# Optimization experiments

Hardware: AMD Instinct MI355X
Metric: run time of the kernel (lower is better)

The kernel has to match this reference:

```python
import math
import jax
import jax.numpy as jnp
from jax import lax

D_MODEL = 1024
BATCH = 4
SEQ = 4096
DEPTH = 2

MEM_LEN = 256
EPS = 1e-6

MLA_HEADS = 4
MLA_Q_RANK = 256
MLA_KV_RANK = 128
MLA_NOPE = 128
MLA_ROPE = 64
MLA_V = 128
MLA_QK = MLA_NOPE + MLA_ROPE
ROPE_THETA = 10000.0
Q_BLOCK = 128

HG_HEADS = 4
HG_DK = 128
HG_DV = 128
HG_KW = HG_HEADS * HG_DK
HG_VW = HG_HEADS * HG_DV
HG_CHUNK = 64

S5_WIDTH = 512
S5_GROUP = 16
S5_GROUPS = S5_WIDTH // S5_GROUP
S5_STATE = 64

RW_HEADS = 8
RW_HEAD = 64
RW_WIDTH = RW_HEADS * RW_HEAD
RW_DECAY_LORA = 64
RW_AAA_LORA = 64
RW_GATE_LORA = 128
RW_MV_LORA = 32
RW_GN_EPS = 64e-5
RW_COLS = 3 * RW_WIDTH + RW_DECAY_LORA + RW_AAA_LORA + RW_GATE_LORA

N_BRANCH = 4
BRANCH_WIDTH = 512

X_HEADS = 4
X_HEAD_DIM = D_MODEL // X_HEADS

D_FF = 2816
CONV_W = 3

COL_SIZES = (MLA_Q_RANK, MLA_KV_RANK, MLA_ROPE,
             HG_KW, HG_KW, HG_VW, HG_VW,
             S5_WIDTH,
             RW_COLS,
             N_BRANCH * D_MODEL)
P_IN = MLA_Q_RANK + MLA_KV_RANK + MLA_ROPE + 2 * HG_KW + 2 * HG_VW + S5_WIDTH + RW_COLS + N_BRANCH * D_MODEL
RW_SIZES = (RW_WIDTH, RW_WIDTH, RW_WIDTH, RW_DECAY_LORA, RW_AAA_LORA, RW_GATE_LORA)


def split_cols(t, sizes):
    out, start = [], 0
    for n in sizes:
        out.append(t[..., start:start + n])
        start += n
    return out


def rmsnorm(x, g, eps=EPS):
    xf = x.astype(jnp.float32)
    y = xf * lax.rsqrt(jnp.mean(xf * xf, axis=-1, keepdims=True) + eps)
    return (y * g.astype(jnp.float32)).astype(x.dtype)


def rope_tables(positions):
    half = MLA_ROPE // 2
    inv_freq = ROPE_THETA ** (-jnp.arange(half, dtype=jnp.float32) / half)
    ang = positions.astype(jnp.float32)[..., None] * inv_freq
    return jnp.cos(ang), jnp.sin(ang)


def apply_rope(t, cos, sin):
    half = t.shape[-1] // 2
    t1, t2 = t[..., :half], t[..., half:]
    cos = cos.astype(t.dtype)
    sin = sin.astype(t.dtype)
    return jnp.concatenate([t1 * cos - t2 * sin, t1 * sin + t2 * cos], axis=-1)


def mla(cq, ckv, k_rope, cos, sin, q_norm, w_uq, kv_norm, w_ukv):
    B, S, _ = cq.shape
    H = MLA_HEADS
    q = (rmsnorm(cq, q_norm) @ w_uq).reshape(B, S, H, MLA_QK)
    kv = (rmsnorm(ckv, kv_norm) @ w_ukv).reshape(B, S, H, MLA_NOPE + MLA_V)
    q = jnp.concatenate([q[..., :MLA_NOPE],
                         apply_rope(q[..., MLA_NOPE:], cos[:, :, None], sin[:, :, None])], axis=-1)
    k_pe = apply_rope(k_rope, cos, sin)
    k = jnp.concatenate([kv[..., :MLA_NOPE],
                         jnp.broadcast_to(k_pe[:, :, None, :], (B, S, H, MLA_ROPE))], axis=-1)
    v = kv[..., MLA_NOPE:]
    q, k, v = (t.transpose(0, 2, 1, 3) for t in (q, k, v))
    nb = S // Q_BLOCK
    q_blocks = q.reshape(B, H, nb, Q_BLOCK, MLA_QK).transpose(2, 0, 1, 3, 4)
    k_pos = jnp.arange(S)
    scale = MLA_QK ** -0.5

    def one_block(args):
        qb, i = args
        s = jnp.einsum('bhqd,bhkd->bhqk', qb, k).astype(jnp.float32) * scale
        q_pos = i * Q_BLOCK + jnp.arange(Q_BLOCK)
        s = jnp.where(k_pos[None, :] <= q_pos[:, None], s, -jnp.inf)
        p = jax.nn.softmax(s, axis=-1).astype(v.dtype)
        return jnp.einsum('bhqk,bhkd->bhqd', p, v)

    o = lax.map(one_block, (q_blocks, jnp.arange(nb)))
    return o.transpose(1, 0, 3, 2, 4).reshape(B, S, H * MLA_V)


def hgrn2(qc, fc, ic, gc, lb, o_norm):
    B, S, _ = qc.shape
    H, C = HG_HEADS, HG_CHUNK
    f = lb + (1.0 - lb) * jax.nn.sigmoid(fc.astype(jnp.float32))
    logf = jnp.log(f)
    k = 1.0 - f

    def chunks(t, d):
        return t.astype(jnp.float32).reshape(B, S // C, C, H, d).transpose(1, 0, 3, 2, 4)

    xs = (chunks(qc, HG_DK), chunks(k, HG_DK), chunks(ic, HG_DV), chunks(logf, HG_DK))
    causal = jnp.tril(jnp.ones((C, C), dtype=bool))

    def step(state, inp):
        q, kk, v, lf = inp
        b = jnp.cumsum(lf, axis=2)
        diff = jnp.where(causal[:, :, None], b[:, :, :, None, :] - b[:, :, None, :, :], -jnp.inf)
        att = jnp.einsum('bhtk,bhsk,bhtsk->bhts', q, kk, jnp.exp(diff))
        o = (jnp.einsum('bhts,bhsv->bhtv', att, v)
             + jnp.einsum('bhtk,bhkv->bhtv', q * jnp.exp(b), state))
        b_last = b[:, :, -1:, :]
        state = (state * jnp.exp(b_last)[:, :, 0, :, None]
                 + jnp.einsum('bhsk,bhsv->bhkv', kk * jnp.exp(b_last - b), v))
        return state, o

    s0 = jnp.zeros((B, H, HG_DK, HG_DV), jnp.float32)
    _, o = lax.scan(step, s0, xs)
    o = o.transpose(1, 0, 3, 2, 4).reshape(B, S, H, HG_DV)
    o = o * lax.rsqrt(jnp.mean(o * o, axis=-1, keepdims=True) + EPS) * o_norm.astype(jnp.float32).reshape(H, HG_DV)
    o = o.reshape(B, S, HG_VW) * jax.nn.sigmoid(gc.astype(jnp.float32))
    return o.astype(qc.dtype)


def s5(u, A_re, A_im, log_step, B_re, B_im, C_re, C_im, D, w_glu, b_glu):
    Bn, S, _ = u.shape
    G, N = S5_GROUPS, S5_STATE
    f32 = jnp.float32
    uf = u.astype(f32).reshape(Bn, S, G, S5_GROUP)
    a_re = jnp.minimum(A_re.astype(f32), -1e-4)
    a_im = A_im.astype(f32)
    dt = jnp.exp(log_step.astype(f32))[:, None]
    mag = jnp.exp(dt * a_re)
    ab_re = mag * jnp.cos(dt * a_im)
    ab_im = mag * jnp.sin(dt * a_im)
    den = a_re * a_re + a_im * a_im
    z_re = ((ab_re - 1.0) * a_re + ab_im * a_im) / den
    z_im = (ab_im * a_re - (ab_re - 1.0) * a_im) / den
    Br, Bi = B_re.astype(f32), B_im.astype(f32)
    bb_re = z_re[..., None] * Br - z_im[..., None] * Bi
    bb_im = z_re[..., None] * Bi + z_im[..., None] * Br
    bu_re = jnp.einsum('bsgc,gnc->bsgn', uf, bb_re)
    bu_im = jnp.einsum('bsgc,gnc->bsgn', uf, bb_im)
    a_re_s = jnp.broadcast_to(ab_re[None, None], (Bn, S, G, N))
    a_im_s = jnp.broadcast_to(ab_im[None, None], (Bn, S, G, N))

    def combine(e1, e2):
        a1r, a1i, b1r, b1i = e1
        a2r, a2i, b2r, b2i = e2
        return (a2r * a1r - a2i * a1i,
                a2r * a1i + a2i * a1r,
                a2r * b1r - a2i * b1i + b2r,
                a2r * b1i + a2i * b1r + b2i)

    _, _, x_re, x_im = lax.associative_scan(combine, (a_re_s, a_im_s, bu_re, bu_im), axis=1)
    y = (jnp.einsum('bsgn,gcn->bsgc', x_re, C_re.astype(f32))
         - jnp.einsum('bsgn,gcn->bsgc', x_im, C_im.astype(f32)))
    y = y.reshape(Bn, S, S5_WIDTH) + D.astype(f32) * u.astype(f32)
    z = jax.nn.gelu(y)
    out = z * jax.nn.sigmoid(z @ w_glu.astype(f32) + b_glu.astype(f32))
    return out.astype(u.dtype)


def token_shift_mix(t, mu):
    prev = jnp.pad(t, ((0, 0), (1, 0), (0, 0)))[:, :-1]
    return t + (prev - t) * mu


def rwkv7(m, h, v_first, vres, w0, w_up, a0, a_up, g_up, k_k, k_a, r_k, ln_w, ln_b):
    B, S, _ = m.shape
    f32 = jnp.float32
    r, k, v, wd, ad, gd = split_cols(m, RW_SIZES)
    w_log = -jax.nn.softplus(-(w0 + jnp.tanh(wd) @ w_up)) - 0.5
    decay = jnp.exp(-jnp.exp(w_log.astype(f32)))
    a = jax.nn.sigmoid(a0 + ad @ a_up)
    g = jax.nn.sigmoid(gd) @ g_up
    if vres is not None:
        v_down, v_up, v_bias = vres
        v = v + (v_first - v) * jax.nn.sigmoid(v_bias + (h @ v_down) @ v_up)
    v_out = v

    def heads(t):
        return t.astype(f32).reshape(B, S, RW_HEADS, RW_HEAD)

    kk = heads(k * k_k)
    kk = kk * lax.rsqrt(jnp.sum(kk * kk, axis=-1, keepdims=True) + 1e-12)
    a_h = heads(a)
    k_a_h = k_a.astype(f32).reshape(RW_HEADS, RW_HEAD)
    k_h = heads(k) * (1.0 + (a_h - 1.0) * k_a_h)
    r_h, v_h, w_h = heads(r), heads(v), heads(decay)

    def step(st, inp):
        r_t, k_t, v_t, w_t, kk_t, a_t = inp
        sa = jnp.einsum('bhvk,bhk->bhv', st, -kk_t)
        st = (st * w_t[:, :, None, :] + sa[..., None] * (kk_t * a_t)[:, :, None, :]
              + v_t[..., None] * k_t[:, :, None, :])
        return st, jnp.einsum('bhvk,bhk->bhv', st, r_t)

    xs = tuple(t.transpose(1, 0, 2, 3) for t in (r_h, k_h, v_h, w_h, kk, a_h))
    s0 = jnp.zeros((B, RW_HEADS, RW_HEAD, RW_HEAD), f32)
    _, y = lax.scan(step, s0, xs)
    y = y.transpose(1, 0, 2, 3)
    mu = jnp.mean(y, axis=-1, keepdims=True)
    var = jnp.mean((y - mu) ** 2, axis=-1, keepdims=True)
    y = ((y - mu) * lax.rsqrt(var + RW_GN_EPS)).reshape(B, S, RW_WIDTH) * ln_w.astype(f32) + ln_b.astype(f32)
    bonus = jnp.sum(r_h * k_h * r_k.astype(f32), axis=-1, keepdims=True) * v_h
    y = (y + bonus.reshape(B, S, RW_WIDTH)) * g.astype(f32)
    return y.astype(m.dtype), v_out


def cross_attn(hq, hm, w_q, w_kv, w_o):
    B, S, D = hq.shape
    M = hm.shape[1]
    q = (hq @ w_q).reshape(B, S, X_HEADS, X_HEAD_DIM)
    kv = (hm @ w_kv).reshape(B, M, 2, X_HEADS, X_HEAD_DIM)
    k, v = kv[:, :, 0], kv[:, :, 1]
    s = jnp.einsum('bshd,bmhd->bhsm', q, k).astype(jnp.float32) * (X_HEAD_DIM ** -0.5)
    p = jax.nn.softmax(s, axis=-1).astype(v.dtype)
    o = jnp.einsum('bhsm,bmhd->bshd', p, v).reshape(B, S, D)
    return o @ w_o


def conv_ffn(h, w_gate_up, conv_w, conv_b, w_down):
    gu = h @ w_gate_up
    gate, up = gu[..., :D_FF], gu[..., D_FF:]
    gate = lax.conv_general_dilated(gate, conv_w[:, None, :].astype(gate.dtype), window_strides=(1,),
                                    padding=[(CONV_W - 1, 0)], dimension_numbers=('NWC', 'WIO', 'NWC'),
                                    feature_group_count=D_FF) + conv_b
# ... rest of the reference not shown
```

## Files before the change

### kernel.hip

```cpp
#include <hip/hip_runtime.h>
#include <hip/hip_cooperative_groups.h>
#include <cstdio>
#include <cstdint>
namespace cg = cooperative_groups;

typedef unsigned short bf16_t;
using bf16x8 = __attribute__((ext_vector_type(8))) short;
using s16x4 = __attribute__((ext_vector_type(4))) short;
using f32x4 = __attribute__((ext_vector_type(4))) float;
using f32x16 = __attribute__((ext_vector_type(16))) float;
using u32x4 = __attribute__((ext_vector_type(4))) unsigned;
#define DI __device__ __forceinline__

constexpr int T_ALL = 16384, SEQ = 4096, DM = 1024, TH = 8192;
constexpr int P_IN = 8896, GATE_OFF = 4800;
constexpr int PLD = 4864;
constexpr int PC_HG = 512, PC_S5 = 2560, PC_RW = 3072;
constexpr int D_FF = 2816;

constexpr size_t al256(size_t x) { return (x + 255) & ~(size_t)255; }
constexpr size_t OFF_WIN = 0;
constexpr size_t OFF_WQ = OFF_WIN + al256((size_t)P_IN * 1024 * 2);
constexpr size_t OFF_WBR = OFF_WQ + al256((size_t)768 * 256 * 2);
constexpr size_t OFF_WOUT = OFF_WBR + al256((size_t)4 * 1024 * 512 * 2);
constexpr size_t OFF_WGLU = OFF_WOUT + al256((size_t)1024 * 1024 * 2);
constexpr size_t OFF_WWUP = OFF_WGLU + al256((size_t)512 * 512 * 2);
constexpr size_t OFF_WAUP = OFF_WWUP + al256((size_t)512 * 64 * 2);
constexpr size_t OFF_WGUP = OFF_WAUP + al256((size_t)512 * 64 * 2);
constexpr size_t OFF_WV = OFF_WGUP + al256((size_t)512 * 128 * 2);
constexpr size_t OFF_WXKV = OFF_WV + al256((size_t)512 * 1024 * 2);
constexpr size_t OFF_S5AB = OFF_WXKV + al256((size_t)2048 * 1024 * 2);
constexpr size_t OFF_S5BB = OFF_S5AB + al256((size_t)32 * 64 * 2 * 4);
constexpr size_t OFF_H = OFF_S5BB + al256((size_t)32 * 64 * 32 * 4);
constexpr size_t OFF_VFIRST = OFF_H + al256((size_t)T_ALL * 1024 * 2);
constexpr size_t OFF_KX = OFF_VFIRST + al256((size_t)T_ALL * 512 * 2);
constexpr size_t OFF_VXT = OFF_KX + al256((size_t)16 * 256 * 256 * 2);
constexpr size_t OFF_HM = OFF_VXT + al256((size_t)16 * 256 * 256 * 2);
constexpr size_t OFF_COS = OFF_HM + al256((size_t)1024 * 1024 * 2);
constexpr size_t OFF_SIN = OFF_COS + al256((size_t)TH * 32 * 4);
constexpr size_t OFF_BAR = OFF_SIN + al256((size_t)TH * 32 * 4);
constexpr size_t OFF_REG = OFF_BAR + 16384;
constexpr size_t R_P = OFF_REG;
constexpr size_t R_CQN = R_P + al256((size_t)TH * PLD * 2);
constexpr size_t R_QP = R_CQN + (size_t)TH * 256 * 2;
constexpr size_t R_KVLAT = R_QP + al256((size_t)TH * 768 * 2);
constexpr size_t R_VT = R_KVLAT + al256((size_t)TH * 192 * 2);
constexpr size_t R_RKV = R_VT + al256((size_t)2 * 128 * 4096 * 2);
constexpr size_t R_ALORA = R_RKV + al256((size_t)TH * 1536 * 2);
constexpr size_t R_YRW = R_ALORA + al256((size_t)TH * 256 * 2);
constexpr size_t R_ZS5 = R_YRW + al256((size_t)TH * 512 * 4);
constexpr size_t R_OHG = R_ZS5 + al256((size_t)TH * 512 * 2);
constexpr size_t R_END1 = R_OHG + al256((size_t)TH * 512 * 2);
constexpr size_t R_YBR = R_CQN;
constexpr size_t R_WXQ = OFF_REG;
constexpr size_t R_WXO = R_WXQ + al256((size_t)1024 * 1024 * 2);
constexpr size_t R_WGU = R_WXO + al256((size_t)1024 * 1024 * 2);
constexpr size_t R_WDOWN = R_WGU + al256((size_t)5632 * 1024 * 2);
constexpr size_t R_QX = R_WDOWN + al256((size_t)1024 * 2816 * 2);
constexpr size_t R_OX = R_QX + al256((size_t)T_ALL * 1024 * 2);
constexpr size_t R_GU = R_QX;
constexpr size_t R_END2 = R_GU + al256((size_t)TH * 5632 * 2);
constexpr size_t WS_NEED = (R_END1 > R_END2 ? R_END1 : R_END2);

constexpr int SMEM_BYTES = 73728;

struct Params {
  const float* in[51];
  const int* pos;
  float* out;
  char* ws;
};

DI bf16_t f2bf(float x) { unsigned u = __float_as_uint(x); u += 0x7fffu + ((u >> 16) & 1u); return (bf16_t)(u >> 16); }
DI float bf2f(bf16_t b) { return __uint_as_float(((unsigned)b) << 16); }
DI unsigned pack2(float a, float b) { return (unsigned)f2bf(a) | ((unsigned)f2bf(b) << 16); }
DI float bflo(unsigned u) { return __uint_as_float(u << 16); }
DI float bfhi(unsigned u) { return __uint_as_float(u & 0xffff0000u); }
DI float sigm(float x) { return __builtin_amdgcn_rcpf(1.f + __expf(-x)); }
template <int CTRL> DI float dppf(float v) {
  return __builtin_bit_cast(float, __builtin_amdgcn_update_dpp(0, __builtin_bit_cast(int, v), CTRL, 0xf, 0xf, false));
}
DI float red8(float v) { v += dppf<0xB1>(v); v += dppf<0x4E>(v); v += dppf<0x141>(v); return v; }
DI float red16(float v) { v = red8(v); v += dppf<0x140>(v); return v; }
DI int TID() { int t = threadIdx.x; asm volatile("" : "+v"(t)); return t; }
#define PHASE_IDS const int tid = TID(); const int lane = tid & 63, wave = tid >> 6; (void)lane; (void)wave;
DI const bf16_t* uniform_ptr(const bf16_t* p) {
  const unsigned long long v = (unsigned long long)p;
  const unsigned lo = __builtin_amdgcn_readfirstlane((unsigned)v), hi = __builtin_amdgcn_readfirstlane((unsigned)(v >> 32));
  return (const bf16_t*)(((unsigned long long)hi << 32) | lo);
}
DI float wave_sum(float v) { for (int o = 32; o > 0; o >>= 1) v += __shfl_xor(v, o); return v; }


#define XB_TMO      128
#define XB_XCNT(j)  (256  + 64 * (j))
#define XB_XSUB(j)  (1280 + 64 * (j))
#define XB_XGEN(j)  (2304 + 64 * (j))
#define XB_TOP      3328
#define XB_TOPGEN   3392
#define XCD_BAR_WORDS 3456
#define XB_SPIN_CAP (1u << 22)
#define LAS __attribute__((address_space(3)))
DI unsigned xb_ld(unsigned* p) { return __hip_atomic_load(p, __ATOMIC_RELAXED, __HIP_MEMORY_SCOPE_AGENT); }
DI unsigned xb_add(unsigned* p, unsigned v) { return __hip_atomic_fetch_add(p, v, __ATOMIC_RELAXED, __HIP_MEMORY_SCOPE_AGENT); }
DI unsigned xb_xcc_id() { return (unsigned)__builtin_amdgcn_s_getreg((3 << 11) | 20) & 0xFu; }
#define XB_SPIN(cond, bar) do { unsigned _sp = 0; while (cond) { __builtin_amdgcn_s_sleep(1); \
    if ((++_sp & 255u) == 0u) { if (xb_ld(&(bar)[XB_TMO])) break; if (_sp > XB_SPIN_CAP) { atomicAdd(&(bar)[XB_TMO], 1u); break; } } } } while (0)
struct XcdBarrier { unsigned* bar; unsigned x; volatile LAS unsigned* st; };
DI XcdBarrier xcd_barrier_post(unsigned* bar, volatile LAS unsigned* st) {
  XcdBarrier b; b.bar = bar; b.x = xb_xcc_id(); b.st = st;
  if (threadIdx.x == 0) (void)xb_add(&bar[XB_XCNT(b.x)], 1u);
  return b;
}
DI void xcd_barrier_complete(unsigned* bar, unsigned x, unsigned& nloc, unsigned& nx) {
  const unsigned G = gridDim.x * gridDim.y * gridDim.z;
  unsigned sum, cnt, mine, sp = 0u;
  for (;;) {
    sum = 0u; cnt = 0u; mine = 0u;
#pragma unroll
    for (unsigned j = 0; j < 16; ++j) { const unsigned c = xb_ld(&bar[XB_XCNT(j)]); sum += c; cnt += (c > 0u) ? 1u : 0u; mine = (j == x) ? c : mine; }
    if (sum == G) break;
    __builtin_amdgcn_s_sleep(1);
    if ((++sp & 255u) == 0u) { if (xb_ld(&bar[XB_TMO])) break; if (sp > XB_SPIN_CAP) { atomicAdd(&bar[XB_TMO], 1u); break; } }
  }
  nloc = mine > 0u ? mine : 1u; nx = cnt > 0u ? cnt : 1u;
}
DI void xcd_barrier(const XcdBarrier& b) {
  asm volatile("s_waitcnt vmcnt(0)" ::: "memory");
// ... 337 lines not shown
    float ps = 0.f;
#pragma unroll
    for (int kb = 0; kb < 2; ++kb)
#pragma unroll
      for (int i = 0; i < 16; ++i) { const float pv = __builtin_amdgcn_exp2f(st[kb][i] - mnew); st[kb][i] = pv; ps += pv; }
    ps += __shfl_xor(ps, 32);
    lrun = lrun * alpha + ps;
    mrun = mnew;
#pragma unroll
    for (int d = 0; d < 4; ++d)
#pragma unroll
      for (int i = 0; i < 16; ++i) ot[d][i] *= alpha;
#pragma unroll
    for (int kb = 0; kb < 2; ++kb)
#pragma unroll
      for (int s2 = 0; s2 < 2; ++s2) {
        unsigned pk[4];
#pragma unroll
        for (int e = 0; e < 4; ++e) pk[e] = pack2(st[kb][8 * s2 + 2 * e], st[kb][8 * s2 + 2 * e + 1]);
        const bf16x8 pb = __builtin_bit_cast(bf16x8, uint4{pk[0], pk[1], pk[2], pk[3]});
#pragma unroll
        for (int d = 0; d < 4; ++d) {
          const bf16_t* vp = Vs + (d * 32 + ql) * 72 + kb * 32 + s2 * 16 + hh * 4;
          const s16x4 lo = *(const s16x4*)vp;
          const s16x4 hi = *(const s16x4*)(vp + 8);
          const bf16x8 av = __builtin_shufflevector(lo, hi, 0, 1, 2, 3, 4, 5, 6, 7);
          ot[d] = __builtin_amdgcn_mfma_f32_32x32x16_bf16(av, pb, ot[d], 0, 0, 0);
        }
      }
    __builtin_amdgcn_sched_barrier(0);
    __syncthreads();
    ATT_LAND();
    __syncthreads();
  }
#undef ATT_ISSUE
#undef ATT_LAND
#undef GLOADS
  const float inv = 1.f / lrun;
#pragma unroll
  for (int d = 0; d < 4; ++d)
#pragma unroll
    for (int g4 = 0; g4 < 4; ++g4) {
      uint2 o; o.x = pack2(ot[d][4 * g4] * inv, ot[d][4 * g4 + 1] * inv); o.y = pack2(ot[d][4 * g4 + 2] * inv, ot[d][4 * g4 + 3] * inv);
      *(uint2*)(out + (size_t)qrow * ldo + d * 32 + 8 * g4 + 4 * hh) = o;
    }
}

DI void rwkv_scan_unit(const Params& p, int l, int u, char* smem) {
  const int tid = TID();
  const int bl = u >> 5, hd = (u >> 2) & 7, rg = u & 3;
  const int kq = tid & 15, g16 = tid >> 4;
  const bf16_t* RKV = (const bf16_t*)(p.ws + R_RKV) + (size_t)bl * SEQ * 1536;
  const bf16_t* Pm = (const bf16_t*)(p.ws + R_P) + (size_t)bl * SEQ * PLD;
  float* Y = (float*)(p.ws + R_YRW) + (size_t)bl * SEQ * 512;
  float* sm = (float*)smem;
  constexpr int BUFF = 5 * 1024 + 256 + 32;
  const int kc = hd * 64 + kq * 4;
  const float4 kk_w = *(const float4*)(p.in[27] + l * 512 + kc);
  const float4 ka_w = *(const float4*)(p.in[28] + l * 512 + kc);
  float S0 = 0.f, S1 = 0.f, S2 = 0.f, S3 = 0.f;
  uint2 g_r, g_k, g_w, g_a; bf16_t g_v;
  auto gload = [&](int c) {
    const int tok = c * 16 + g16;
    g_r = *(const uint2*)(RKV + (size_t)tok * 1536 + kc);
    g_k = *(const uint2*)(RKV + (size_t)tok * 1536 + 512 + kc);
    g_v = RKV[(size_t)tok * 1536 + 1024 + hd * 64 + rg * 16 + kq];
    g_w = *(const uint2*)(Pm + (size_t)tok * PLD + PC_RW + kc);
    g_a = *(const uint2*)(Pm + (size_t)tok * PLD + PC_RW + 512 + kc);
  };
  auto derive = [&](int buf) {
    float* b = sm + buf * BUFF;
    const float r[4] = {bflo(g_r.x), bfhi(g_r.x), bflo(g_r.y), bfhi(g_r.y)};
    const float k[4] = {bflo(g_k.x), bfhi(g_k.x), bflo(g_k.y), bfhi(g_k.y)};
    const float w[4] = {bflo(g_w.x), bfhi(g_w.x), bflo(g_w.y), bfhi(g_w.y)};
    const float a[4] = {bflo(g_a.x), bfhi(g_a.x), bflo(g_a.y), bfhi(g_a.y)};
    const float kkw[4] = {kk_w.x, kk_w.y, kk_w.z, kk_w.w};
    const float kaw[4] = {ka_w.x, ka_w.y, ka_w.z, ka_w.w};
    float kk[4], ss = 0.f;
#pragma unroll
    for (int e = 0; e < 4; ++e) { kk[e] = k[e] * kkw[e]; ss += kk[e] * kk[e]; }
    ss = red16(ss);
    const float rn = rsqrtf(ss + 1e-12f);
    float dwr[4], dw[4], dk[4], dn[4], db[4];
    float br = 0.f, khr = 0.f;
#pragma unroll
    for (int e = 0; e < 4; ++e) {
      dw[e] = __expf(-0.6065306597126334f * sigm(w[e]));
      const float kn = kk[e] * rn;
      dn[e] = -kn; db[e] = kn * a[e];
      dk[e] = k[e] * (1.f + (a[e] - 1.f) * kaw[e]);
      dwr[e] = dw[e] * r[e];
      br += db[e] * r[e]; khr += dk[e] * r[e];
    }
    br = red16(br); khr = red16(khr);
#pragma unroll
    for (int e = 0; e < 4; ++e) dwr[e] += dn[e] * br;
    *(float4*)(b + 0 * 1024 + g16 * 64 + kq * 4) = float4{dwr[0], dwr[1], dwr[2], dwr[3]};
    *(float4*)(b + 1 * 1024 + g16 * 64 + kq * 4) = float4{dw[0], dw[1], dw[2], dw[3]};
    *(float4*)(b + 2 * 1024 + g16 * 64 + kq * 4) = float4{dk[0], dk[1], dk[2], dk[3]};
    *(float4*)(b + 3 * 1024 + g16 * 64 + kq * 4) = float4{dn[0], dn[1], dn[2], dn[3]};
    *(float4*)(b + 4 * 1024 + g16 * 64 + kq * 4) = float4{db[0], db[1], db[2], db[3]};
    b[5 * 1024 + g16 * 16 + kq] = bf2f(g_v);
    if (kq == 0) b[5 * 1024 + 256 + g16] = khr;
  };
  __syncthreads();
  gload(0); derive(0);
  __syncthreads();
  constexpr int NC = SEQ / 16;
  for (int c = 0; c < NC; ++c) {
    if (c + 1 < NC) gload(c + 1);
    const float* b = sm + (c & 1) * BUFF;
    float ysel = 0.f;
    float4 nk = *(const float4*)(b + 3 * 1024 + kq * 4);
    float4 w = *(const float4*)(b + 1 * 1024 + kq * 4);
    float4 bb = *(const float4*)(b + 4 * 1024 + kq * 4);
    float4 kh = *(const float4*)(b + 2 * 1024 + kq * 4);
    float4 wr = *(const float4*)(b + 0 * 1024 + kq * 4);
    float v = b[5 * 1024 + g16];
    float khrs = b[5 * 1024 + 256];
#pragma unroll
    for (int t = 0; t < 16; ++t) {
      float4 nk2, w2, bb2, kh2, wr2; float v2, khrs2;
      if (t < 15) {
        nk2 = *(const float4*)(b + 3 * 1024 + (t + 1) * 64 + kq * 4);
        w2 = *(const float4*)(b + 1 * 1024 + (t + 1) * 64 + kq * 4);
        bb2 = *(const float4*)(b + 4 * 1024 + (t + 1) * 64 + kq * 4);
        kh2 = *(const float4*)(b + 2 * 1024 + (t + 1) * 64 + kq * 4);
        wr2 = *(const float4*)(b + 0 * 1024 + (t + 1) * 64 + kq * 4);
        v2 = b[5 * 1024 + (t + 1) * 16 + g16];
        khrs2 = b[5 * 1024 + 256 + t + 1];
      }
      float sa = S0 * nk.x + S1 * nk.y + S2 * nk.z + S3 * nk.w;
      float yy = S0 * wr.x + S1 * wr.y + S2 * wr.z + S3 * wr.w;
      sa = red16(sa);
      yy = red16(yy);
      S0 = S0 * w.x + sa * bb.x + v * kh.x;
      S1 = S1 * w.y + sa * bb.y + v * kh.y;
      S2 = S2 * w.z + sa * bb.z + v * kh.z;
      S3 = S3 * w.w + sa * bb.w + v * kh.w;
      yy += v * khrs;
      ysel = (kq == t) ? yy : ysel;
      if (t < 15) { nk = nk2; w = w2; bb = bb2; kh = kh2; wr = wr2; v = v2; khrs = khrs2; }
    }
    Y[(size_t)(c * 16 + kq) * 512 + hd * 64 + rg * 16 + g16] = ysel;
    if (c + 1 < NC) derive((c + 1) & 1);
    __syncthreads();
  }
}

DI void hgrn_scan_unit(const Params& p, int l, int u, char* smem) {
  const int tid = TID();
  const int bl = u >> 5, hd = (u >> 3) & 3, vg = u & 7;
  const int kq = tid & 15, g16 = tid >> 4;
  const bf16_t* Pm = (const bf16_t*)(p.ws + R_P) + (size_t)bl * SEQ * PLD;
  bf16_t* Og = (bf16_t*)(p.ws + R_OHG) + (size_t)bl * SEQ * 512;
  float* sm = (float*)smem;
  constexpr int BUFF = 2 * 2048 + 256 + 16;
  const int kc = hd * 128 + kq * 8;
  float lb[8];
#pragma unroll
  for (int e = 0; e < 8; ++e) {
    if (l == 0) lb[e] = 0.f;
    else { const float x0 = p.in[9][kc + e], x1 = p.in[9][512 + kc + e]; lb[e] = 1.f / (1.f + expf(x0 - x1)); }
  }
  float S[8];
#pragma unroll
  for (int e = 0; e < 8; ++e) S[e] = 0.f;
  uint4 g_q, g_f; bf16_t g_v;
  const int vcol = PC_HG + 1024 + hd * 128 + vg * 16;
  auto gload = [&](int c) {
    const int tok = c * 16 + g16;
    g_q = *(const uint4*)(Pm + (size_t)tok * PLD + PC_HG + kc);
    g_f = *(const uint4*)(Pm + (size_t)tok * PLD + PC_HG + 512 + kc);
    g_v = Pm[(size_t)tok * PLD + vcol + kq];
  };
  auto derive = [&](int buf) {
    float* b = sm + buf * BUFF;
    const unsigned qu[4] = {g_q.x, g_q.y, g_q.z, g_q.w}, fu[4] = {g_f.x, g_f.y, g_f.z, g_f.w};
    float fq[8], f[8], cs = 0.f;
#pragma unroll
    for (int e = 0; e < 8; ++e) {
      const float q = (e & 1) ? bfhi(qu[e >> 1]) : bflo(qu[e >> 1]);
      const float fx = (e & 1) ? bfhi(fu[e >> 1]) : bflo(fu[e >> 1]);
      f[e] = lb[e] + (1.f - lb[e]) * sigm(fx);
      fq[e] = f[e] * q;
      cs += (1.f - f[e]) * q;
    }
    cs = red16(cs);
    *(float4*)(b + g16 * 128 + kq * 8) = float4{fq[0], fq[1], fq[2], fq[3]};
    *(float4*)(b + g16 * 128 + kq * 8 + 4) = float4{fq[4], fq[5], fq[6], fq[7]};
    *(float4*)(b + 2048 + g16 * 128 + kq * 8) = float4{f[0], f[1], f[2], f[3]};
    *(float4*)(b + 2048 + g16 * 128 + kq * 8 + 4) = float4{f[4], f[5], f[6], f[7]};
    b[4096 + g16 * 16 + kq] = bf2f(g_v);
    if (kq == 0) b[4096 + 256 + g16] = cs;
  };
  __syncthreads();
  gload(0); derive(0);
  __syncthreads();
  constexpr int NC = SEQ / 16;
  for (int c = 0; c < NC; ++c) {
    if (c + 1 < NC) gload(c + 1);
    const float* b = sm + (c & 1) * BUFF;
    float osel = 0.f;
#pragma unroll
    for (int t = 0; t < 16; ++t) {
      const float4 q0 = *(const float4*)(b + t * 128 + kq * 8), q1 = *(const float4*)(b + t * 128 + kq * 8 + 4);
      const float4 f0 = *(const float4*)(b + 2048 + t * 128 + kq * 8), f1 = *(const float4*)(b + 2048 + t * 128 + kq * 8 + 4);
      const float v = b[4096 + t * 16 + g16];
      const float cs = b[4096 + 256 + t];
      const float fq[8] = {q0.x, q0.y, q0.z, q0.w, q1.x, q1.y, q1.z, q1.w};
      const float f[8] = {f0.x, f0.y, f0.z, f0.w, f1.x, f1.y, f1.z, f1.w};
      float o = 0.f;
#pragma unroll
      for (int e = 0; e < 8; ++e) { o += S[e] * fq[e]; S[e] = f[e] * (S[e] - v) + v; }
      o = red16(o) + v * cs;
      osel = (kq == t) ? o : osel;
    }
    Og[(size_t)(c * 16 + kq) * 512 + hd * 128 + vg * 16 + g16] = f2bf(osel);
    if (c + 1 < NC) derive((c + 1) & 1);
    __syncthreads();
  }
}

DI void s5_scan_unit(const Params& p, int l, int u, char* smem) {
  const int tid = TID(), lane = tid & 63, wave = tid >> 6;
  const int idx = u * 4 + wave, bl = idx >> 5, g = idx & 31;
  const bf16_t* Pm = (const bf16_t*)(p.ws + R_P) + (size_t)bl * SEQ * PLD + PC_S5 + g * 16;
  bf16_t* Z = (bf16_t*)(p.ws + R_ZS5) + (size_t)bl * SEQ * 512 + g * 16;
  constexpr int BUS = 132;
  float* buT = (float*)smem + wave * (16 * BUS);
  bf16_t* hist = (bf16_t*)(smem + 4 * 16 * BUS * 4) + wave * (16 * 136);
  const float2 ab = *(const float2*)((const float*)(p.ws + OFF_S5AB) + (g * 64 + lane) * 2);
  const int l16 = lane & 15, quad = lane >> 4;
  bf16x8 bbf[8];
  {
    const float* bbp = (const float*)(p.ws + OFF_S5BB);
#pragma unroll
    for (int jb = 0; jb < 8; ++jb) {
      const int col = jb * 16 + l16, nn = col & 63, im = col >> 6;
      unsigned pk[4] = {0u, 0u, 0u, 0u};
      if (quad < 2) {
        const float* src = bbp + (size_t)(g * 64 + nn) * 32 + im * 16 + quad * 8;
#pragma unroll
        for (int e = 0; e < 4; ++e) pk[e] = pack2(src[2 * e], src[2 * e + 1]);
      }
      bbf[jb] = __builtin_bit_cast(bf16x8, uint4{pk[0], pk[1], pk[2], pk[3]});
    }
  }
  bf16x8 cf[4];
  {
    const float* Cre = p.in[16] + (size_t)l * 32768 + (size_t)(g * 16 + l16) * 64;
    const float* Cim = p.in[17] + (size_t)l * 32768 + (size_t)(g * 16 + l16) * 64;
#pragma unroll
    for (int ks = 0; ks < 4; ++ks) {
      unsigned pk[4];
#pragma unroll
      for (int e = 0; e < 4; ++e) {
        const int k = ks * 32 + quad * 8 + 2 * e;
        const float v0 = (k < 64) ? Cre[k] : -Cim[k - 64];
        const float v1 = (k < 64) ? Cre[k + 1] : -Cim[k + 1 - 64];
        pk[e] = pack2(v0, v1);
      }
      cf[ks] = __builtin_bit_cast(bf16x8, uint4{pk[0], pk[1], pk[2], pk[3]});
    }
  }
  const float dcoef = p.in[18][l * 512 + g * 16 + l16];
  float xr = 0.f, xi = 0.f;
  uint4 ua = uint4{0u, 0u, 0u, 0u};
  bf16_t ue[4];
  auto gload = [&](int c) {
    if (quad < 2) ua = *(const uint4*)(Pm + (size_t)(c * 16 + l16) * PLD + quad * 8);
// ... 30 lines not shown
    f32x4 acc = {0.f, 0.f, 0.f, 0.f};
#pragma unroll
    for (int ks = 0; ks < 4; ++ks) {
      const bf16x8 a = *(const bf16x8*)(hist + l16 * 136 + ks * 32 + quad * 8);
      acc = __builtin_amdgcn_mfma_f32_16x16x32_bf16(a, cf[ks], acc, 0, 0, 0);
    }
#pragma unroll
    for (int r = 0; r < 4; ++r) {
      const int t = quad * 4 + r;
      const float y = acc[r] + dcoef * us[r];
      const float z = y * sigm(1.5957691216057308f * (y + 0.044715f * y * y * y));
      Z[(size_t)(c * 16 + t) * 512 + l16] = f2bf(z);
    }
  }
}

#define GSYNC() xcd_barrier(xb)
#define TILE_MAP(u_, ntm_, tm_, tn_) { const int _x = (u_) & 7, _li = (u_) >> 3, _per = (ntm_) >> 3; tm_ = _x * _per + (_li % _per); tn_ = _li / _per; }
__global__ void __launch_bounds__(256, 2) mega_kernel(Params p) {
  cg::grid_group grid = cg::this_grid();
  __shared__ __attribute__((aligned(16))) char smem[SMEM_BYTES];
  __shared__ uint4 xb_words;
  const int bid = blockIdx.x, nb = gridDim.x;
  if (p.ws == nullptr) grid.sync();
  if (threadIdx.x == 0) xb_words = make_uint4(0u, 0u, 0u, 0u);
  __syncthreads();
  const XcdBarrier xb = xcd_barrier_post((unsigned*)(p.ws + OFF_BAR), (volatile LAS unsigned*)&xb_words);
  char* ws = p.ws;
  float* X = p.out;
  bf16_t* Wt_in = (bf16_t*)(ws + OFF_WIN);
  bf16_t* Wt_q = (bf16_t*)(ws + OFF_WQ);
  bf16_t* Wt_br = (bf16_t*)(ws + OFF_WBR);
  bf16_t* Wt_out = (bf16_t*)(ws + OFF_WOUT);
  bf16_t* Wt_glu = (bf16_t*)(ws + OFF_WGLU);
  bf16_t* Wt_wup = (bf16_t*)(ws + OFF_WWUP);
  bf16_t* Wt_aup = (bf16_t*)(ws + OFF_WAUP);
  bf16_t* Wt_gup = (bf16_t*)(ws + OFF_WGUP);
  bf16_t* Wt_v = (bf16_t*)(ws + OFF_WV);
  bf16_t* Wt_xkv = (bf16_t*)(ws + OFF_WXKV);
  bf16_t* Hb = (bf16_t*)(ws + OFF_H);
  bf16_t* Vfirst = (bf16_t*)(ws + OFF_VFIRST);
  bf16_t* Kx = (bf16_t*)(ws + OFF_KX);
  bf16_t* VxT = (bf16_t*)(ws + OFF_VXT);
  bf16_t* Hm = (bf16_t*)(ws + OFF_HM);
  float* CosT = (float*)(ws + OFF_COS);
  float* SinT = (float*)(ws + OFF_SIN);
  bf16_t* Pm = (bf16_t*)(ws + R_P);
  bf16_t* Cqn = (bf16_t*)(ws + R_CQN);
  bf16_t* Qp = (bf16_t*)(ws + R_QP);
  bf16_t* KVlat = (bf16_t*)(ws + R_KVLAT);
  bf16_t* VTm = (bf16_t*)(ws + R_VT);
  bf16_t* RKV = (bf16_t*)(ws + R_RKV);
  bf16_t* Alora = (bf16_t*)(ws + R_ALORA);
  float* Yrw = (float*)(ws + R_YRW);
  bf16_t* Zs5 = (bf16_t*)(ws + R_ZS5);
  bf16_t* Ybr = (bf16_t*)(ws + R_YBR);
  bf16_t* Wt_xq = (bf16_t*)(ws + R_WXQ);
  bf16_t* Wt_xo = (bf16_t*)(ws + R_WXO);
  bf16_t* Wt_gu = (bf16_t*)(ws + R_WGU);
  bf16_t* Wt_down = (bf16_t*)(ws + R_WDOWN);
  bf16_t* Qx = (bf16_t*)(ws + R_QX);
  bf16_t* Ox = (bf16_t*)(ws + R_OX);
  bf16_t* GU = (bf16_t*)(ws + R_GU);
  const float LOG2E = 1.4426950408889634f;

  for (int l = 0; l < 2; ++l) {
    {
      PHASE_IDS
      const float* w_in = p.in[4] + (size_t)l * 1024 * P_IN;
      transpose_all(w_in, P_IN, 1024, P_IN, Wt_in, bid, nb, smem);
      transpose_all(p.in[36] + (size_t)l * 512 * 1024, 1024, 512, 1024, Wt_br + (size_t)1 * 1024 * 512, bid, nb, smem);
      transpose_all(p.in[37] + (size_t)l * 512 * 1024, 1024, 512, 1024, Wt_br + (size_t)2 * 1024 * 512, bid, nb, smem);
      transpose_all(p.in[38] + (size_t)l * 512 * 1024, 1024, 512, 1024, Wt_br + (size_t)3 * 1024 * 512, bid, nb, smem);
      transpose_all(p.in[39] + (size_t)l * 1024 * 1024, 1024, 1024, 1024, Wt_out, bid, nb, smem);
      transpose_all(p.in[19] + (size_t)l * 512 * 512, 512, 512, 512, Wt_glu, bid, nb, smem);
      transpose_all(p.in[23] + (size_t)l * 64 * 512, 512, 64, 512, Wt_wup, bid, nb, smem);
      transpose_all(p.in[25] + (size_t)l * 64 * 512, 512, 64, 512, Wt_aup, bid, nb, smem);
      transpose_all(p.in[26] + (size_t)l * 128 * 512, 512, 128, 512, Wt_gup, bid, nb, smem);
      transpose_all(p.in[43] + (size_t)l * 1024 * 2048, 2048, 1024, 2048, Wt_xkv, bid, nb, smem);
      const int gtid = bid * 256 + tid, gsz = nb * 256;
      {
        const float* w_uq = p.in[6] + (size_t)l * 256 * 768;
        const float* w_ukv = p.in[8] + (size_t)l * 128 * 1024;
        for (int e = gtid; e < 768 * 256; e += gsz) {
          const int n = e >> 8, kq = e & 255, hh = n / 192, j = n % 192;
          float v;
          if (j >= 128) v = w_uq[kq * 768 + n];
          else {
            const float4* a = (const float4*)(w_uq + kq * 768 + hh * 192);
            const float4* b = (const float4*)(w_ukv + j * 1024 + hh * 256);
            float v0 = 0.f, v1 = 0.f, v2 = 0.f, v3 = 0.f;
#pragma unroll 8
            for (int d = 0; d < 32; ++d) { const float4 x = a[d], y = b[d]; v0 += x.x * y.x; v1 += x.y * y.y; v2 += x.z * y.z; v3 += x.w * y.w; }
            v = (v0 + v1) + (v2 + v3);
          }
          Wt_q[e] = f2bf(v);
        }
        const float* w_bm = p.in[35] + (size_t)l * 512 * 1024;
        for (int e = gtid; e < 1024 * 512; e += gsz) {
          const int n = e & 1023, kk = e >> 10, hh = kk >> 7, j = kk & 127;
          const float* a = w_ukv + j * 1024 + hh * 256 + 128;
          const float* bcol = w_bm + (size_t)(hh * 128) * 1024 + n;
          float v0 = 0.f, v1 = 0.f, v2 = 0.f, v3 = 0.f;
#pragma unroll 4
          for (int d = 0; d < 128; d += 4) {
            const float4 x = *(const float4*)(a + d);
            v0 += x.x * bcol[(size_t)(d + 0) * 1024]; v1 += x.y * bcol[(size_t)(d + 1) * 1024];
// ... 201 lines not shown
              }
            } else {
              gemm_acc<128>(Alora + (size_t)tm * 128 * 256 + 128, 256, Wt_gup + (size_t)tn * 128 * 128, 128, 128, smem, acc);
              EPI4_FOR(128) {
                const int row = tm * 128 + EPI_ROW, n = tn * 128 + EPI4_COL(128);
                *(uint2*)(Pm + (size_t)row * PLD + PC_RW + 1024 + n) = pack4(acc[i][j]);
              }
            }
          } else {
            const int w2 = u - nq - 3 * nl, tn = w2 % 4, tm = w2 / 4;
            gemm_acc<128>(Hh + (size_t)tm * 128 * 1024, 1024, Wt_v + (size_t)tn * 128 * 1024, 1024, 1024, smem, acc);
            const float* vb = p.in[34];
            EPI4_FOR(128) {
              const int row = tm * 128 + EPI_ROW, n = tn * 128 + EPI4_COL(128);
              const float4 b4 = *(const float4*)(vb + n);
              const f32x4 lg = acc[i][j] + f32x4{b4.x, b4.y, b4.z, b4.w};
              const f32x4 vc = unpack4(*(const uint2*)(RKV + (size_t)row * 1536 + 1024 + n));
              const f32x4 vf = unpack4(*(const uint2*)(Vfirst + ((size_t)half * TH + row) * 512 + n));
              f32x4 o;
#pragma unroll
              for (int r = 0; r < 4; ++r) o[r] = vc[r] + (vf[r] - vc[r]) * sigm(lg[r]);
              *(uint2*)(RKV + (size_t)row * 1536 + 1024 + n) = pack4(o);
            }
          }
        }
      }
      GSYNC();
      {
        int first, count, step;
        if (nb == 512) {
          if (bid < 144) { first = bid; count = 1; step = 0; }
          else {
            int pi = -1;
            if (bid < 256) pi = bid - 144; else if (bid >= 400 && bid < 416) pi = 112 + (bid - 400);
            first = 144 + pi; count = (pi >= 0) ? 2 : 0; step = 255 - 2 * pi;
          }
        } else { first = bid; step = nb; count = (bid < 400) ? (400 - bid + nb - 1) / nb : 0; }
#pragma unroll 1
        for (int q = 0; q < count; ++q) {
          const int u = first + q * step;
          if (u < 144) {
            __builtin_amdgcn_s_setprio(3);
            if (u < 64) rwkv_scan_unit(p, l, u, smem);
            else if (u < 128) hgrn_scan_unit(p, l, u - 64, smem);
            else s5_scan_unit(p, l, u - 128, smem);
            __builtin_amdgcn_s_setprio(0);
          } else {
            const int it = u - 144, qt = 31 - (it >> 3), bl = (it >> 2) & 1, hh = it & 3;
            attn_item_pf<192, true>(Qp + (size_t)bl * SEQ * 768 + hh * 192, 768, KVlat + (size_t)bl * SEQ * 192, 192,
                                    VTm + (size_t)bl * 128 * SEQ, SEQ, (qt * 128 + 128) / 64, qt * 128,
                                    Pm + (size_t)bl * SEQ * PLD + hh * 128, PLD, smem);
          }
        }
      }
      GSYNC();
      {
      PHASE_IDS
        const int nglu = 64 * 4;
        for (int u = bid; u < nglu; u += nb) {
          int tm, tn; TILE_MAP(u, 64, tm, tn);
          f32x4 acc[4][4];
          zero_acc<4>(acc);
          gemm_acc<128>(Zs5 + (size_t)tm * 128 * 512, 512, Wt_glu + (size_t)tn * 128 * 512, 512, 512, smem, acc);
          const float* bg = p.in[20] + l * 512;
          EPI4_FOR(128) {
            const int row = tm * 128 + EPI_ROW, n = tn * 128 + EPI4_COL(128);
            const f32x4 z = unpack4(*(const uint2*)(Zs5 + (size_t)row * 512 + n));
            const float4 b4 = *(const float4*)(bg + n);
            const f32x4 lg = acc[i][j] + f32x4{b4.x, b4.y, b4.z, b4.w};
            f32x4 o;
#pragma unroll
            for (int r = 0; r < 4; ++r) o[r] = z[r] * sigm(lg[r]);
            *(uint2*)(Pm + (size_t)row * PLD + PC_S5 + n) = pack4(o);
          }
        }
        const float* k_a = p.in[28] + l * 512;
        const float* r_k = p.in[29] + l * 512;
        const float* ln_w = p.in[30] + l * 512;
        const float* ln_b = p.in[31] + l * 512;
        const float* o_norm = p.in[10] + l * 512;
        for (int tk = bid * 4 + wave; tk < TH; tk += nb * 4) {
          const int c0 = lane * 8;
          {
            const float4 y0 = *(const float4*)(Yrw + (size_t)tk * 512 + c0), y1 = *(const float4*)(Yrw + (size_t)tk * 512 + c0 + 4);
            const float y[8] = {y0.x, y0.y, y0.z, y0.w, y1.x, y1.y, y1.z, y1.w};
            const uint4 ru = *(const uint4*)(RKV + (size_t)tk * 1536 + c0);
            const uint4 ku = *(const uint4*)(RKV + (size_t)tk * 1536 + 512 + c0);
            const uint4 vu = *(const uint4*)(RKV + (size_t)tk * 1536 + 1024 + c0);
            const uint4 au = *(const uint4*)(Pm + (size_t)tk * PLD + PC_RW + 512 + c0);
            const uint4 gu = *(const uint4*)(Pm + (size_t)tk * PLD + PC_RW + 1024 + c0);
            const unsigned ra[4] = {ru.x, ru.y, ru.z, ru.w}, ka[4] = {ku.x, ku.y, ku.z, ku.w}, va[4] = {vu.x, vu.y, vu.z, vu.w};
            const unsigned aa[4] = {au.x, au.y, au.z, au.w}, ga[4] = {gu.x, gu.y, gu.z, gu.w};
            float rr[8], kh[8], vv[8], gg[8];
            float sm1 = 0.f, bsum = 0.f;
#pragma unroll
            for (int e = 0; e < 8; ++e) {
              const unsigned sh = (e & 1);
              rr[e] = sh ? bfhi(ra[e >> 1]) : bflo(ra[e >> 1]);
              const float kx = sh ? bfhi(ka[e >> 1]) : bflo(ka[e >> 1]);
              vv[e] = sh ? bfhi(va[e >> 1]) : bflo(va[e >> 1]);
              const float a = sh ? bfhi(aa[e >> 1]) : bflo(aa[e >> 1]);
              gg[e] = sh ? bfhi(ga[e >> 1]) : bflo(ga[e >> 1]);
              kh[e] = kx * (1.f + (a - 1.f) * k_a[c0 + e]);
              sm1 += y[e];
              bsum += rr[e] * kh[e] * r_k[c0 + e];
            }
            sm1 = red8(sm1); bsum = red8(bsum);
            const float mean = sm1 * (1.f / 64.f);
            float vs = 0.f;
#pragma unroll
            for (int e = 0; e < 8; ++e) { const float d = y[e] - mean; vs += d * d; }
            vs = red8(vs);
            const float rstd = rsqrtf(vs * (1.f / 64.f) + 64e-5f);
            float o[8];
#pragma unroll
            for (int e = 0; e < 8; ++e) o[e] = (((y[e] - mean) * rstd) * ln_w[c0 + e] + ln_b[c0 + e] + bsum * vv[e]) * gg[e];
            uint4 ov; ov.x = pack2(o[0], o[1]); ov.y = pack2(o[2], o[3]); ov.z = pack2(o[4], o[5]); ov.w = pack2(o[6], o[7]);
            *(uint4*)(RKV + (size_t)tk * 1536 + c0) = ov;
          }
          {
            bf16_t* op = Pm + (size_t)tk * PLD + PC_HG + 1024 + c0;
            const uint4 ou = *(const uint4*)((const bf16_t*)(ws + R_OHG) + (size_t)tk * 512 + c0);
            const uint4 gu = *(const uint4*)(Pm + (size_t)tk * PLD + PC_HG + 1536 + c0);
            const unsigned oa[4] = {ou.x, ou.y, ou.z, ou.w}, ga[4] = {gu.x, gu.y, gu.z, gu.w};
            float o[8], ss = 0.f;
#pragma unroll
            for (int e = 0; e < 4; ++e) { o[2 * e] = bflo(oa[e]); o[2 * e + 1] = bfhi(oa[e]); }
#pragma unroll
            for (int e = 0; e < 8; ++e) ss += o[e] * o[e];
            ss = red16(ss);
            const float rs = rsqrtf(ss * (1.f / 128.f) + 1e-6f);
            float r8[8];
#pragma unroll
            for (int e = 0; e < 8; ++e) {
              const float gte = (e & 1) ? bfhi(ga[e >> 1]) : bflo(ga[e >> 1]);
              r8[e] = o[e] * rs * o_norm[c0 + e] * sigm(gte);
            }
            uint4 ov; ov.x = pack2(r8[0], r8[1]); ov.y = pack2(r8[2], r8[3]); ov.z = pack2(r8[4], r8[5]); ov.w = pack2(r8[6], r8[7]);
            *(uint4*)op = ov;
          }
        }
      }
      GSYNC();
      {
        int par6 = 0;
        auto brA = [&](int m, int tm_, int& lda_) -> const bf16_t* {
          const bf16_t* Ao;
          if (m == 0) { Ao = Pm; lda_ = PLD; }
          else if (m == 1) { Ao = Pm + PC_HG + 1024; lda_ = PLD; }
          else if (m == 2) { Ao = Pm + PC_S5; lda_ = PLD; }
          else { Ao = RKV; lda_ = 1536; }
          return Ao + (size_t)tm_ * 128 * lda_;
        };
        for (int u = bid; u < 64 * 16; u += nb) {
          int tm, tn; TILE_MAP(u, 64, tm, tn);
          const bool has_next = (u + nb < 64 * 16);
          int tmn = tm, tnn = tn; if (has_next) TILE_MAP(u + nb, 64, tmn, tnn);
          f32x4 yacc[4][2];
          zero_acc<2>(yacc);
#pragma unroll 1
          for (int m = 0; m < 4; ++m) {
            f32x4 ag[4][2];
            zero_acc<2>(ag);
            int ldo; const bf16_t* Ao = brA(m, tm, ldo);
            const bf16_t* Bo = Wt_br + ((size_t)m * 1024 + tn * 64) * 512;
            gemm_acc<64>(Hh + (size_t)tm * 128 * 1024, 1024, Wt_in + (size_t)(GATE_OFF + m * 1024 + tn * 64) * 1024, 1024, 1024, smem, ag,
                         Ao, ldo, Bo, 512, !(m == 0 && u == bid), par6);
#pragma unroll
            for (int i = 0; i < 4; ++i)
#pragma unroll
              for (int j = 0; j < 2; ++j)
#pragma unroll
                for (int r = 0; r < 4; ++r) ag[i][j][r] = sigm(ag[i][j][r]);
            f32x4 ao[4][2];
            zero_acc<2>(ao);
            const int mn = (m < 3) ? m + 1 : 0;
            const int tmx = (m < 3) ? tm : tmn, tnx = (m < 3) ? tn : tnn;
            const bool self = (m == 3) && !has_next;
            const bf16_t* An = self ? Ao : Hh + (size_t)tmx * 128 * 1024;
            const bf16_t* Bn = self ? Bo : Wt_in + (size_t)(GATE_OFF + mn * 1024 + tnx * 64) * 1024;
            gemm_acc<64>(Ao, ldo, Bo, 512, 512, smem, ao, An, self ? ldo : 1024, Bn, self ? 512 : 1024, true, par6);
#pragma unroll
            for (int i = 0; i < 4; ++i)
#pragma unroll
              for (int j = 0; j < 2; ++j)
#pragma unroll
                for (int r = 0; r < 4; ++r) yacc[i][j][r] += ag[i][j][r] * ao[i][j][r];
          }
          {
            f32x4 (&acc)[4][2] = yacc;
            EPI4_FOR(64) {
              const int row = tm * 128 + EPI_ROW, n = tn * 64 + EPI4_COL(64);
              *(uint2*)(Ybr + (size_t)row * 1024 + n) = pack4(acc[i][j]);
            }
          }
        }
      }
      GSYNC();
      {
        int par = 0;
        for (int u = bid; u < 64 * 8; u += nb) {
          int tm, tn; TILE_MAP(u, 64, tm, tn);
          int tmn = tm, tnn = tn; if (u + nb < 64 * 8) TILE_MAP(u + nb, 64, tmn, tnn);
          f32x4 acc[4][4];
          zero_acc<4>(acc);
          gemm_acc<128>(Ybr + (size_t)tm * 128 * 1024, 1024, Wt_out + (size_t)tn * 128 * 1024, 1024, 1024, smem, acc,
                        Ybr + (size_t)tmn * 128 * 1024, 1024, Wt_out + (size_t)tnn * 128 * 1024, 1024, u != bid, par);
          EPI4_FOR(128) {
            const int row = half * TH + tm * 128 + EPI_ROW, n = tn * 128 + EPI4_COL(128);
            float4* xp = (float4*)(X + (size_t)row * 1024 + n);
            float4 xv = *xp; xv.x += acc[i][j][0]; xv.y += acc[i][j][1]; xv.z += acc[i][j][2]; xv.w += acc[i][j][3];
            *xp = xv;
          }
        }
      }
      GSYNC();
    }

    {
      transpose_all(p.in[42] + (size_t)l * 1024 * 1024, 1024, 1024, 1024, Wt_xq, bid, nb, smem);
      transpose_all(p.in[44] + (size_t)l * 1024 * 1024, 1024, 1024, 1024, Wt_xo, bid, nb, smem);
      transpose_all(p.in[46] + (size_t)l * 1024 * 5632, 5632, 1024, 5632, Wt_gu, bid, nb, smem);
      transpose_all(p.in[49] + (size_t)l * 2816 * 1024, 1024, 2816, 1024, Wt_down, bid, nb, smem);
      rmsnorm_rows(X, p.in[40] + l * 1024, Hb, nullptr, T_ALL, bid, nb);
    }
    GSYNC();
    {
      const float qs = 0.0625f * LOG2E;
      int par = 0;
      for (int u = bid; u < 128 * 8; u += nb) {
        int tm, tn; TILE_MAP(u, 128, tm, tn);
        int tmn = tm, tnn = tn; if (u + nb < 128 * 8) TILE_MAP(u + nb, 128, tmn, tnn);
        f32x4 acc[4][4];
        zero_acc<4>(acc);
        gemm_acc<128>(Hb + (size_t)tm * 128 * 1024, 1024, Wt_xq + (size_t)tn * 128 * 1024, 1024, 1024, smem, acc,
                      Hb + (size_t)tmn * 128 * 1024, 1024, Wt_xq + (size_t)tnn * 128 * 1024, 1024, u != bid, par);
        EPI4_FOR(128) {
          const int row = tm * 128 + EPI_ROW, n = tn * 128 + EPI4_COL(128);
          *(uint2*)(Qx + (size_t)row * 1024 + n) = pack4(acc[i][j] * qs);
        }
      }
    }
    GSYNC();
    {
      for (int u = bid; u < 1024; u += nb) {
// ... 137 lines not shown
```

Before: 6.061 ms.

## Precompute merge gates as uint8 during scan phase, widen branch GEMM tiles

The sigmoid merge-gate GEMM moves out of the branch-combine phase. It now runs on blocks left idle during the recurrent-scan phase (blocks 416-511 when 512 blocks launch), and the gates are stored as 8-bit quantized values. The branch combine then only does the four branch GEMMs with 128-wide tiles and dequantizes the gates in the epilogue. Smaller changes: the RWKV scan output is stored in bf16 instead of f32, the HGRN scan writes in place into the projection buffer, and the bf16 conversion uses the hardware conversion builtin. This trades gate precision (1/255 steps) and extra workspace for less critical-path GEMM work and less memory traffic.

```diff
diff --git a/kernel.hip b/kernel.hip
--- a/kernel.hip
+++ b/kernel.hip
@@ -46,11 +46,12 @@
 constexpr size_t R_KVLAT = R_QP + al256((size_t)TH * 768 * 2);
 constexpr size_t R_VT = R_KVLAT + al256((size_t)TH * 192 * 2);
 constexpr size_t R_RKV = R_VT + al256((size_t)2 * 128 * 4096 * 2);
-constexpr size_t R_ALORA = R_RKV + al256((size_t)TH * 1536 * 2);
-constexpr size_t R_YRW = R_ALORA + al256((size_t)TH * 256 * 2);
-constexpr size_t R_ZS5 = R_YRW + al256((size_t)TH * 512 * 4);
-constexpr size_t R_OHG = R_ZS5 + al256((size_t)TH * 512 * 2);
-constexpr size_t R_END1 = R_OHG + al256((size_t)TH * 512 * 2);
+constexpr size_t R_YRW = R_RKV + al256((size_t)TH * 1536 * 2);
+constexpr size_t R_ZS5 = R_YRW + al256((size_t)TH * 512 * 2);
+constexpr size_t R_ALORA = R_ZS5 + al256((size_t)TH * 512 * 2);
+constexpr size_t R_G8 = R_ALORA;
+constexpr size_t R_END1 = R_G8 + al256((size_t)TH * 4096);
+static_assert(R_END1 <= ((size_t)256 << 20), "workspace plan exceeds the guaranteed 256 MiB");
 constexpr size_t R_YBR = R_CQN;
 constexpr size_t R_WXQ = OFF_REG;
 constexpr size_t R_WXO = R_WXQ + al256((size_t)1024 * 1024 * 2);
@@ -71,9 +72,11 @@
   char* ws;
 };
 
-DI bf16_t f2bf(float x) { unsigned u = __float_as_uint(x); u += 0x7fffu + ((u >> 16) & 1u); return (bf16_t)(u >> 16); }
+DI bf16_t f2bf(float x) { return __builtin_bit_cast(unsigned short, (__bf16)x); }
 DI float bf2f(bf16_t b) { return __uint_as_float(((unsigned)b) << 16); }
-DI unsigned pack2(float a, float b) { return (unsigned)f2bf(a) | ((unsigned)f2bf(b) << 16); }
+typedef __bf16 bf16v2_t __attribute__((ext_vector_type(2)));
+typedef float f32v2_t __attribute__((ext_vector_type(2)));
+DI unsigned pack2(float a, float b) { const f32v2_t v = {a, b}; return __builtin_bit_cast(unsigned, __builtin_convertvector(v, bf16v2_t)); }
 DI float bflo(unsigned u) { return __uint_as_float(u << 16); }
 DI float bfhi(unsigned u) { return __uint_as_float(u & 0xffff0000u); }
 DI float sigm(float x) { return __builtin_amdgcn_rcpf(1.f + __expf(-x)); }
@@ -517,7 +520,7 @@
   const int kq = tid & 15, g16 = tid >> 4;
   const bf16_t* RKV = (const bf16_t*)(p.ws + R_RKV) + (size_t)bl * SEQ * 1536;
   const bf16_t* Pm = (const bf16_t*)(p.ws + R_P) + (size_t)bl * SEQ * PLD;
-  float* Y = (float*)(p.ws + R_YRW) + (size_t)bl * SEQ * 512;
+  bf16_t* Y = (bf16_t*)(p.ws + R_YRW) + (size_t)bl * SEQ * 512;
   float* sm = (float*)smem;
   constexpr int BUFF = 5 * 1024 + 256 + 32;
   const int kc = hd * 64 + kq * 4;
@@ -607,7 +610,7 @@
       ysel = (kq == t) ? yy : ysel;
       if (t < 15) { nk = nk2; w = w2; bb = bb2; kh = kh2; wr = wr2; v = v2; khrs = khrs2; }
     }
-    Y[(size_t)(c * 16 + kq) * 512 + hd * 64 + rg * 16 + g16] = ysel;
+    Y[(size_t)(c * 16 + kq) * 512 + hd * 64 + rg * 16 + g16] = f2bf(ysel);
     if (c + 1 < NC) derive((c + 1) & 1);
     __syncthreads();
   }
@@ -617,8 +620,7 @@
   const int tid = TID();
   const int bl = u >> 5, hd = (u >> 3) & 3, vg = u & 7;
   const int kq = tid & 15, g16 = tid >> 4;
-  const bf16_t* Pm = (const bf16_t*)(p.ws + R_P) + (size_t)bl * SEQ * PLD;
-  bf16_t* Og = (bf16_t*)(p.ws + R_OHG) + (size_t)bl * SEQ * 512;
+  bf16_t* Pm = (bf16_t*)(p.ws + R_P) + (size_t)bl * SEQ * PLD;
   float* sm = (float*)smem;
   constexpr int BUFF = 2 * 2048 + 256 + 16;
   const int kc = hd * 128 + kq * 8;
@@ -681,7 +683,7 @@
       o = red16(o) + v * cs;
       osel = (kq == t) ? o : osel;
     }
-    Og[(size_t)(c * 16 + kq) * 512 + hd * 128 + vg * 16 + g16] = f2bf(osel);
+    Pm[(size_t)(c * 16 + kq) * PLD + vcol + g16] = f2bf(osel);
     if (c + 1 < NC) derive((c + 1) & 1);
     __syncthreads();
   }
@@ -818,7 +820,7 @@
   bf16_t* VTm = (bf16_t*)(ws + R_VT);
   bf16_t* RKV = (bf16_t*)(ws + R_RKV);
   bf16_t* Alora = (bf16_t*)(ws + R_ALORA);
-  float* Yrw = (float*)(ws + R_YRW);
+  bf16_t* Yrw = (bf16_t*)(ws + R_YRW);
   bf16_t* Zs5 = (bf16_t*)(ws + R_ZS5);
   bf16_t* Ybr = (bf16_t*)(ws + R_YBR);
   bf16_t* Wt_xq = (bf16_t*)(ws + R_WXQ);
@@ -1126,6 +1128,25 @@
                                     Pm + (size_t)bl * SEQ * PLD + hh * 128, PLD, smem);
           }
         }
+        {
+          unsigned char* G8 = (unsigned char*)(ws + R_G8);
+          int g0, gs;
+          if (nb == 512) { g0 = (bid >= 416) ? bid - 416 : 2048; gs = 96; } else { g0 = bid; gs = nb; }
+#pragma unroll 1
+          for (int t = g0; t < 2048; t += gs) {
+            const int tm = t >> 5, tn = t & 31;
+            f32x4 acc[4][4];
+            zero_acc<4>(acc);
+            gemm_acc<128>(Hh + (size_t)tm * 128 * 1024, 1024, Wt_in + (size_t)(GATE_OFF + tn * 128) * 1024, 1024, 1024, smem, acc);
+            EPI4_FOR(128) {
+              const int row = tm * 128 + EPI_ROW, n = tn * 128 + EPI4_COL(128);
+              unsigned q = 0;
+#pragma unroll
+              for (int r = 0; r < 4; ++r) q |= ((unsigned)(sigm(acc[i][j][r]) * 255.f + 0.5f)) << (8 * r);
+              *(unsigned*)(G8 + (size_t)row * 4096 + n) = q;
+            }
+          }
+        }
       }
       GSYNC();
       {
@@ -1156,8 +1177,8 @@
         for (int tk = bid * 4 + wave; tk < TH; tk += nb * 4) {
           const int c0 = lane * 8;
           {
-            const float4 y0 = *(const float4*)(Yrw + (size_t)tk * 512 + c0), y1 = *(const float4*)(Yrw + (size_t)tk * 512 + c0 + 4);
-            const float y[8] = {y0.x, y0.y, y0.z, y0.w, y1.x, y1.y, y1.z, y1.w};
+            const uint4 yu = *(const uint4*)(Yrw + (size_t)tk * 512 + c0);
+            const float y[8] = {bflo(yu.x), bfhi(yu.x), bflo(yu.y), bfhi(yu.y), bflo(yu.z), bfhi(yu.z), bflo(yu.w), bfhi(yu.w)};
             const uint4 ru = *(const uint4*)(RKV + (size_t)tk * 1536 + c0);
             const uint4 ku = *(const uint4*)(RKV + (size_t)tk * 1536 + 512 + c0);
             const uint4 vu = *(const uint4*)(RKV + (size_t)tk * 1536 + 1024 + c0);
@@ -1194,7 +1215,7 @@
           }
           {
             bf16_t* op = Pm + (size_t)tk * PLD + PC_HG + 1024 + c0;
-            const uint4 ou = *(const uint4*)((const bf16_t*)(ws + R_OHG) + (size_t)tk * 512 + c0);
+            const uint4 ou = *(const uint4*)op;
             const uint4 gu = *(const uint4*)(Pm + (size_t)tk * PLD + PC_HG + 1536 + c0);
             const unsigned oa[4] = {ou.x, ou.y, ou.z, ou.w}, ga[4] = {gu.x, gu.y, gu.z, gu.w};
             float o[8], ss = 0.f;
@@ -1218,6 +1239,7 @@
       GSYNC();
       {
         int par6 = 0;
+        const unsigned char* G8 = (const unsigned char*)(ws + R_G8);
         auto brA = [&](int m, int tm_, int& lda_) -> const bf16_t* {
           const bf16_t* Ao;
           if (m == 0) { Ao = Pm; lda_ = PLD; }
@@ -1226,45 +1248,36 @@
           else { Ao = RKV; lda_ = 1536; }
           return Ao + (size_t)tm_ * 128 * lda_;
         };
-        for (int u = bid; u < 64 * 16; u += nb) {
+        for (int u = bid; u < 64 * 8; u += nb) {
           int tm, tn; TILE_MAP(u, 64, tm, tn);
-          const bool has_next = (u + nb < 64 * 16);
+          const bool has_next = (u + nb < 64 * 8);
           int tmn = tm, tnn = tn; if (has_next) TILE_MAP(u + nb, 64, tmn, tnn);
-          f32x4 yacc[4][2];
-          zero_acc<2>(yacc);
+          f32x4 yacc[4][4];
+          zero_acc<4>(yacc);
 #pragma unroll 1
           for (int m = 0; m < 4; ++m) {
-            f32x4 ag[4][2];
-            zero_acc<2>(ag);
+            f32x4 ao[4][4];
+            zero_acc<4>(ao);
             int ldo; const bf16_t* Ao = brA(m, tm, ldo);
-            const bf16_t* Bo = Wt_br + ((size_t)m * 1024 + tn * 64) * 512;
-            gemm_acc<64>(Hh + (size_t)tm * 128 * 1024, 1024, Wt_in + (size_t)(GATE_OFF + m * 1024 + tn * 64) * 1024, 1024, 1024, smem, ag,
-                         Ao, ldo, Bo, 512, !(m == 0 && u == bid), par6);
-#pragma unroll
-            for (int i = 0; i < 4; ++i)
-#pragma unroll
-              for (int j = 0; j < 2; ++j)
-#pragma unroll
-                for (int r = 0; r < 4; ++r) ag[i][j][r] = sigm(ag[i][j][r]);
-            f32x4 ao[4][2];
-            zero_acc<2>(ao);
+            const bf16_t* Bo = Wt_br + ((size_t)m * 1024 + tn * 128) * 512;
             const int mn = (m < 3) ? m + 1 : 0;
             const int tmx = (m < 3) ? tm : tmn, tnx = (m < 3) ? tn : tnn;
-            const bool self = (m == 3) && !has_next;
-            const bf16_t* An = self ? Ao : Hh + (size_t)tmx * 128 * 1024;
-            const bf16_t* Bn = self ? Bo : Wt_in + (size_t)(GATE_OFF + mn * 1024 + tnx * 64) * 1024;
-            gemm_acc<64>(Ao, ldo, Bo, 512, 512, smem, ao, An, self ? ldo : 1024, Bn, self ? 512 : 1024, true, par6);
-#pragma unroll
-            for (int i = 0; i < 4; ++i)
-#pragma unroll
-              for (int j = 0; j < 2; ++j)
-#pragma unroll
-                for (int r = 0; r < 4; ++r) yacc[i][j][r] += ag[i][j][r] * ao[i][j][r];
+            int ldn; const bf16_t* An = brA(mn, tmx, ldn);
+            const bf16_t* Bn = Wt_br + ((size_t)mn * 1024 + tnx * 128) * 512;
+            gemm_acc<128>(Ao, ldo, Bo, 512, 512, smem, ao, An, ldn, Bn, 512, !(m == 0 && u == bid), par6);
+            {
+              EPI4_FOR(128) {
+                const int row = tm * 128 + EPI_ROW, n = tn * 128 + EPI4_COL(128);
+                const unsigned q = *(const unsigned*)(G8 + (size_t)row * 4096 + m * 1024 + n);
+#pragma unroll
+                for (int r = 0; r < 4; ++r) yacc[i][j][r] += ao[i][j][r] * ((float)((q >> (8 * r)) & 255u) * (1.f / 255.f));
+              }
+            }
           }
           {
-            f32x4 (&acc)[4][2] = yacc;
-            EPI4_FOR(64) {
-              const int row = tm * 128 + EPI_ROW, n = tn * 64 + EPI4_COL(64);
+            f32x4 (&acc)[4][4] = yacc;
+            EPI4_FOR(128) {
+              const int row = tm * 128 + EPI_ROW, n = tn * 128 + EPI4_COL(128);
               *(uint2*)(Ybr + (size_t)row * 1024 + n) = pack4(acc[i][j]);
             }
           }
```

New measurement: 5.665 ms. 6.5% less time.
